# Kernel optimization log

Measured on AMD Instinct MI355X. Metric: run time of the kernel, lower is better.

## Reference

```python
"""Hybrid streaming-encoder trunk: 2 layers of parallel head groups (Hymba-style).

Each layer applies pre-RMSNorm, then ONE combined input projection whose columns
are split between two token-mixer head groups:
  A) multi-scale retention (RetNet), chunkwise-recurrent form, chunk-causal
  B) differential attention (Diff-Transformer) with ALiBi and a block-causal chunk mask
Each group has a SiLU gate path of its own width (Mamba-block style widening).
The gated group outputs are concatenated and sent through ONE output projection,
then added to the residual. 16 learned meta tokens are prepended, and a final
RMSNorm is applied. The meta tokens are dropped from the output.

Inputs:  x (BATCH, SEQ, D_MODEL) float32 plus per-layer parameters stacked on a
         leading DEPTH axis.
Output:  (BATCH, SEQ, D_MODEL)
"""
import jax, jax.numpy as jnp
from jax import lax
import numpy as np

D_MODEL = 2048
BATCH = 4
SEQ = 2048
DEPTH = 2

CHUNK = 64
N_META = 16
FRONT_PAD = CHUNK - N_META
Q_BLOCK = 128
EPS = 1e-6

RET_WIDTH = D_MODEL // 2
RET_DV = 128
RET_HEADS = RET_WIDTH // RET_DV
RET_DK = 128
RET_QK = RET_HEADS * RET_DK

DIFF_WIDTH = D_MODEL // 2
DIFF_DH = 64
DIFF_DV = 2 * DIFF_DH
DIFF_HEADS = DIFF_WIDTH // DIFF_DV
DIFF_QK = DIFF_HEADS * 2 * DIFF_DH

MIX_WIDTH = RET_WIDTH + DIFF_WIDTH
IN_SIZES = [RET_QK, RET_QK, RET_WIDTH, RET_WIDTH, DIFF_QK, DIFF_QK, DIFF_WIDTH, DIFF_WIDTH]
IN_WIDTH = sum(IN_SIZES)


def rms_norm(x, g):
    xf = x.astype(jnp.float32)
    y = xf * lax.rsqrt(jnp.mean(xf * xf, axis=-1, keepdims=True) + EPS)
    return (y * g).astype(x.dtype)


def head_layer_norm(o, g):
    B, L, H, E = o.shape
    of = o.astype(jnp.float32)
    mu = jnp.mean(of, axis=-1, keepdims=True)
    var = jnp.mean((of - mu) ** 2, axis=-1, keepdims=True)
    y = ((of - mu) * lax.rsqrt(var + EPS)).reshape(B, L, H * E)
    return (y * g).astype(o.dtype)


def head_rms_norm(o, g):
    B, L, H, E = o.shape
    of = o.astype(jnp.float32)
    y = (of * lax.rsqrt(jnp.mean(of * of, axis=-1, keepdims=True) + EPS)).reshape(B, L, H * E)
    return (y * g).astype(o.dtype)


def retention(q, k, v, valid):
    B, L, H, DK = q.shape
    DV = v.shape[-1]
    N = L // CHUNK
    log_g = jnp.log(1.0 - 2.0 ** (-5.0 - jnp.arange(H, dtype=jnp.float32)))
    k = k * (valid[None, :, None, None].astype(k.dtype) * (DK ** -0.5))
    qc = q.reshape(B, N, CHUNK, H, DK)
    kc = k.reshape(B, N, CHUNK, H, DK)
    vc = v.reshape(B, N, CHUNK, H, DV)
    idx = jnp.arange(CHUNK, dtype=jnp.float32)
    dist = jnp.abs(idx[:, None] - idx[None, :])
    dmat = jnp.exp(log_g[:, None, None] * dist).astype(v.dtype)
    s = jnp.einsum('bnthd,bnshd->bnhts', qc, kc) * dmat
    intra = jnp.einsum('bnhts,bnshe->bnthe', s, vc)
    zeta = jnp.exp(log_g[:, None] * (CHUNK - 1 - idx)[None, :]).astype(v.dtype)
    kv = jnp.einsum('bnshd,hs,bnshe->bnhde', kc, zeta, vc)
    chunk_decay = jnp.exp(log_g * CHUNK).astype(v.dtype)[None, :, None, None]

    def step(state, kv_n):
        return chunk_decay * state + kv_n, state

    init = jnp.zeros((B, H, DK, DV), kv.dtype)
    _, prev = lax.scan(step, init, jnp.moveaxis(kv, 1, 0))
    prev = jnp.moveaxis(prev, 0, 1)
    xi = jnp.exp(log_g[:, None] * (idx + 1.0)[None, :]).astype(v.dtype)
    cross = jnp.einsum('bnthd,bnhde,ht->bnthe', qc, prev, xi)
    return (intra + cross).reshape(B, L, H, DV)


def diff_attention(q, k, v, valid, lam):
    B, L, H, _, DH = q.shape
    nb = L // Q_BLOCK
    slopes = 2.0 ** (-8.0 * jnp.arange(1, H + 1, dtype=jnp.float32) / H)
    kpos = jnp.arange(L)
    kchunk = kpos // CHUNK
    qb_all = jnp.moveaxis(q.reshape(B, nb, Q_BLOCK, H, 2, DH), 1, 0)
    starts = jnp.arange(nb, dtype=jnp.int32) * Q_BLOCK
    scale = DH ** -0.5

    def block(args):
        qb, start = args
        qpos = start + jnp.arange(Q_BLOCK, dtype=jnp.int32)
        dist = jnp.abs(qpos[:, None] - kpos[None, :]).astype(jnp.float32)
        bias = -slopes[:, None, None] * dist
        allowed = (kchunk[None, :] <= (qpos // CHUNK)[:, None]) & valid[None, :]
        s = jnp.einsum('bqhcd,bkhcd->bhcqk', qb, k).astype(jnp.float32) * scale
        s = jnp.where(allowed[None, None, None], s + bias[None, :, None], -jnp.inf)
        p = jax.nn.softmax(s, axis=-1)
        a = p[:, :, 0] - lam * p[:, :, 1]
        return jnp.einsum('bhqk,bkhe->bqhe', a.astype(v.dtype), v)

    o = lax.map(block, (qb_all, starts))
    return jnp.moveaxis(o, 0, 1).reshape(B, L, H, v.shape[-1])


def hybrid_layer(h, valid, g_norm, w_in, w_out, g_ret, g_diff, lq1, lk1, lq2, lk2, lam_init):
    B, L, _ = h.shape
    u = rms_norm(h, g_norm)
    proj = u @ w_in
    offs = np.cumsum(IN_SIZES)[:-1].tolist()
    rq, rk, rv, rgate, dq, dk, dv, dgate = jnp.split(proj, offs, axis=-1)
    r = retention(rq.reshape(B, L, RET_HEADS, RET_DK), rk.reshape(B, L, RET_HEADS, RET_DK),
                  rv.reshape(B, L, RET_HEADS, RET_DV), valid)
    r = head_layer_norm(r, g_ret) * jax.nn.silu(rgate)
    lam = (jnp.exp(jnp.sum(lq1.astype(jnp.float32) * lk1.astype(jnp.float32)))
           - jnp.exp(jnp.sum(lq2.astype(jnp.float32) * lk2.astype(jnp.float32))) + lam_init)
    d = diff_attention(dq.reshape(B, L, DIFF_HEADS, 2, DIFF_DH), dk.reshape(B, L, DIFF_HEADS, 2, DIFF_DH),
                       dv.reshape(B, L, DIFF_HEADS, DIFF_DV), valid, lam)
    d = head_rms_norm(d, g_diff) * (1.0 - lam_init) * jax.nn.silu(dgate)
    y = jnp.concatenate([r, d], axis=-1) @ w_out
    return h + y


def setup_inputs(seed: int = 0) -> dict:
    key = jax.random.key(seed)
    ks = jax.random.split(key, 13)
    f32 = jnp.float32
    return {
        'x': jax.random.normal(ks[0], (BATCH, SEQ, D_MODEL), f32),
        'meta_tokens': jax.random.normal(ks[1], (N_META, D_MODEL), f32),
        'norm_g': 1.0 + 0.01 * jax.random.normal(ks[2], (DEPTH, D_MODEL), f32),
        'w_in': jax.random.normal(ks[3], (DEPTH, D_MODEL, IN_WIDTH), f32) * D_MODEL ** -0.5,
        'w_out': jax.random.normal(ks[4], (DEPTH, MIX_WIDTH, D_MODEL), f32) * MIX_WIDTH ** -0.5,
        'ret_norm_g': 1.0 + 0.01 * jax.random.normal(ks[5], (DEPTH, RET_WIDTH), f32),
        'diff_norm_g': 1.0 + 0.01 * jax.random.normal(ks[6], (DEPTH, DIFF_WIDTH), f32),
        'lambda_q1': 0.1 * jax.random.normal(ks[7], (DEPTH, DIFF_DH), f32),
        'lambda_k1': 0.1 * jax.random.normal(ks[8], (DEPTH, DIFF_DH), f32),
        'lambda_q2': 0.1 * jax.random.normal(ks[9], (DEPTH, DIFF_DH), f32),
        'lambda_k2': 0.1 * jax.random.normal(ks[10], (DEPTH, DIFF_DH), f32),
        'final_norm_g': 1.0 + 0.01 * jax.random.normal(ks[11], (D_MODEL,), f32),
    }


def reference(x, meta_tokens, norm_g, w_in, w_out, ret_norm_g, diff_norm_g,
              lambda_q1, lambda_k1, lambda_q2, lambda_k2, final_norm_g):
    B, S, D = x.shape
    total = CHUNK + S
    Lp = -(-total // Q_BLOCK) * Q_BLOCK
    meta = jnp.broadcast_to(meta_tokens[None].astype(x.dtype), (B, N_META, D))
    h = jnp.concatenate([jnp.zeros((B, FRONT_PAD, D), x.dtype), meta, x,
                         jnp.zeros((B, Lp - total, D), x.dtype)], axis=1)
    pos = jnp.arange(Lp)
    valid = (pos >= FRONT_PAD) & (pos < total)
    for i in range(DEPTH):
        lam_init = 0.8 - 0.6 * float(np.exp(-0.3 * i))
        h = hybrid_layer(h, valid, norm_g[i], w_in[i], w_out[i], ret_norm_g[i], diff_norm_g[i],
                         lambda_q1[i], lambda_k1[i], lambda_q2[i], lambda_k2[i], lam_init)
    h = rms_norm(h, final_norm_g)
    return h[:, CHUNK:CHUNK + S]
```

## Files before the change

kernel.hip:

```cpp
#include <hip/hip_runtime.h>
#include <hip/hip_cooperative_groups.h>
#include <cstdio>
namespace cg = cooperative_groups;

typedef unsigned short bf16_t;
typedef short bf16x8 __attribute__((ext_vector_type(8)));
typedef short s16x4 __attribute__((ext_vector_type(4)));
typedef float f32x4 __attribute__((ext_vector_type(4)));
typedef float f32x2 __attribute__((ext_vector_type(2)));
typedef unsigned u32x4 __attribute__((ext_vector_type(4)));
typedef unsigned u32x2 __attribute__((ext_vector_type(2)));
typedef __bf16 bf16x2_t __attribute__((ext_vector_type(2)));
#define DI __device__ __forceinline__
#define LAS __attribute__((address_space(3)))
#define MFMA16(a, b, c) __builtin_amdgcn_mfma_f32_16x16x32_bf16((a), (b), (c), 0, 0, 0)

constexpr int LROW = 2112;
constexpr int MROWS = 4 * LROW;
constexpr int DM = 2048;
constexpr int NIN = 8192;
constexpr int NCH = 33;
constexpr float LOG2E = 1.4426950408889634f;
constexpr int SMEM_BYTES = 147456 + 64;

// ... 193 lines not shown
#define XB_TMO      128
#define XB_XCNT(j)  (256  + 64 * (j))
#define XB_XSUB(j)  (1280 + 64 * (j))
#define XB_XGEN(j)  (2304 + 64 * (j))
#define XB_TOP      3328
#define XB_TOPGEN   3392
#define XCD_BAR_WORDS 3456
#define XB_SPIN_CAP (1u << 18)
DI unsigned xb_ld(unsigned* p) { return __hip_atomic_load(p, __ATOMIC_RELAXED, __HIP_MEMORY_SCOPE_AGENT); }
DI unsigned xb_add(unsigned* p, unsigned v) { return __hip_atomic_fetch_add(p, v, __ATOMIC_RELAXED, __HIP_MEMORY_SCOPE_AGENT); }
DI unsigned xb_xcc_id() { return (unsigned)__builtin_amdgcn_s_getreg((3 << 11) | 20) & 0xFu; }
#define XB_SPIN(cond, bar) do { unsigned _sp = 0; while (cond) { __builtin_amdgcn_s_sleep(1); \
    if ((++_sp & 255u) == 0u) { if (xb_ld(&(bar)[XB_TMO])) break; if (_sp > XB_SPIN_CAP) { atomicAdd(&(bar)[XB_TMO], 1u); break; } } } } while (0)
struct XcdBarrier { unsigned* bar; unsigned x; volatile LAS unsigned* st; };
DI XcdBarrier xcd_barrier_post(unsigned* bar, volatile LAS unsigned* st) {
  XcdBarrier b; b.bar = bar; b.x = xb_xcc_id(); b.st = st;
  if (threadIdx.x == 0) (void)xb_add(&bar[XB_XCNT(b.x)], 1u);
  return b;
}
DI void xcd_barrier_complete(unsigned* bar, unsigned x, unsigned& nloc, unsigned& nx) {
  const unsigned G = gridDim.x * gridDim.y * gridDim.z;
  unsigned sum, cnt, mine, sp = 0u;
  for (;;) {
    sum = 0u; cnt = 0u; mine = 0u;
#pragma unroll
    for (unsigned j = 0; j < 16; ++j) { const unsigned c = xb_ld(&bar[XB_XCNT(j)]); sum += c; cnt += (c > 0u) ? 1u : 0u; mine = (j == x) ? c : mine; }
    if (sum == G) break;
    __builtin_amdgcn_s_sleep(1);
    if ((++sp & 255u) == 0u) { if (xb_ld(&bar[XB_TMO])) break; if (sp > XB_SPIN_CAP) { atomicAdd(&bar[XB_TMO], 1u); break; } }
  }
  nloc = mine > 0u ? mine : 1u; nx = cnt > 0u ? cnt : 1u;
}
DI void xcd_barrier(const XcdBarrier& b) {
  asm volatile("s_waitcnt vmcnt(0)" ::: "memory");
  __syncthreads();
  if (threadIdx.x == 0) {
    unsigned* bar = b.bar;
    __builtin_amdgcn_s_waitcnt(0);
    unsigned nloc = b.st[0], nx = b.st[1];
    if (nloc == 0u) { xcd_barrier_complete(bar, b.x, nloc, nx); b.st[0] = nloc; b.st[1] = nx; }
    const unsigned old = xb_add(&bar[XB_XSUB(b.x)], 1u);
    const unsigned gen = old / nloc;
    if (old + 1u == (gen + 1u) * nloc) {
      __builtin_amdgcn_fence(__ATOMIC_RELEASE, "agent");
      asm volatile("s_waitcnt vmcnt(0)" ::: "memory");
      const unsigned og = xb_add(&bar[XB_TOP], 1u);
      const unsigned tg = og / nx;
      if (og + 1u == (tg + 1u) * nx) xb_add(&bar[XB_TOPGEN], 1u);
      else XB_SPIN(xb_ld(&bar[XB_TOPGEN]) == tg, bar);
      __builtin_amdgcn_fence(__ATOMIC_ACQUIRE, "agent");
      xb_add(&bar[XB_XGEN(b.x)], 1u);
      asm volatile("s_waitcnt vmcnt(0)" ::: "memory");
    } else {
      XB_SPIN(xb_ld(&bar[XB_XGEN(b.x)]) == gen, bar);
      __builtin_amdgcn_fence(__ATOMIC_ACQUIRE, "agent");
      asm volatile("s_waitcnt vmcnt(0)" ::: "memory");
    }
  }
  __syncthreads();
}

DI void tile_map(int wgid, int nM, int nN, int& pm, int& pn) {
  const int nwg = nM * nN;
  { int q = nwg / 8, r = nwg % 8, xcd = wgid % 8, off = wgid / 8; wgid = (xcd < r ? xcd * (q + 1) : r * (q + 1) + (xcd - r) * q) + off; }
  const int nig = 8 * nN, gid = wgid / nig, fm = gid * 8, gsz = min(nM - fm, 8);
  pm = fm + ((wgid % nig) % gsz); pn = (wgid % nig) / gsz;
}

struct Sched1 {
  const bf16_t* hb; const bf16_t* W; int ubeg, uend;
  DI bool next(int i, Unit& u) const {
    const int U = ubeg + i * (int)gridDim.x + (int)blockIdx.x; if (U >= uend) return false;
    int pm, pn;
    if (U < 928) tile_map(U, 29, 32, pm, pn);
    else if (U < 1024) { const int q = U - 928, c = q % 24; pm = 29 + q / 24; pn = c < 12 ? c : c + 4; }
    else { const int q = U - 1024, g = q & 7; pm = 29 + (q >> 3); pn = g < 4 ? 12 + g : 24 + g; }
    u.mt = pm; u.nt = pn; u.k0 = 0; u.nkt = 32; const int g = pn >> 2; u.tr = (g == 1 || g == 2 || g == 6) ? 1 : 0; return true;
  }
  DI const char* pa(const Unit& u) const { return u.tr ? (const char*)W + (size_t)u.nt * TSTEP : (const char*)hb + (size_t)u.mt * TSTEP; }
  DI const char* pb(const Unit& u) const { return u.tr ? (const char*)hb + (size_t)u.mt * TSTEP : (const char*)W + (size_t)u.nt * TSTEP; }
};
struct Sched2 {
  const bf16_t* mix; const bf16_t* W;
  DI bool next(int i, Unit& u) const {
    const int U = i * (int)gridDim.x + (int)blockIdx.x; if (U >= 256 + 64) return false;
    if (U < 256) { int pm, pn; tile_map(U, 32, 8, pm, pn); u.mt = pm; u.nt = pn; u.tr = 0; u.k0 = 0; u.nkt = 32; }
    else { const int j = U - 256; u.mt = 32; u.nt = j >> 3; u.tr = 1 + (j & 7); u.k0 = (j & 7) * 256; u.nkt = 4; }
    return true;
  }
  DI const char* pa(const Unit& u) const { return (const char*)mix + (size_t)u.mt * TSTEP + (size_t)u.k0 * 2; }
  DI const char* pb(const Unit& u) const { return (const char*)W + (size_t)u.nt * TSTEP + (size_t)u.k0 * 2; }
};

DI void acc_zero(f32x4 (&acc)[2][2][4][2]) {
#pragma unroll
  for (int a = 0; a < 2; ++a)
#pragma unroll
    for (int b = 0; b < 2; ++b)
#pragma unroll
      for (int m = 0; m < 4; ++m)
#pragma unroll
        for (int n = 0; n < 2; ++n) acc[a][b][m][n] = (f32x4){0.f, 0.f, 0.f, 0.f};
}
struct Epi1 {
  bf16_t* proj; bf16_t* T; const float* ss;
  DI void init(f32x4 (&acc)[2][2][4][2], const Unit&, int, int, int, int) const { acc_zero(acc); }
  DI void operator()(const f32x4 (&acc)[2][2][4][2], const Unit& u, int wr, int wc, int fr, int fq) const {
    const int g = u.nt >> 2;
    if (!u.tr) {
      const float sc = (g == 4) ? 0.125f * LOG2E : 1.f;
      const int n0 = u.nt * 256 + wc * 32 + fq * 8;
#pragma unroll
      for (int ai = 0; ai < 2; ++ai)
#pragma unroll
        for (int mi = 0; mi < 4; ++mi) {
          const int m = u.mt * 256 + ai * 128 + wr * 64 + mi * 16 + fr;
          const float rs = rsqrtf(ss[m] * (1.f / 2048.f) + 1e-6f) * sc;
          bf16_t* rowp = proj + (size_t)m * NIN + n0;
#pragma unroll
          for (int bj = 0; bj < 2; ++bj) {
            const f32x4 a = acc[ai][bj][mi][0], c = acc[ai][bj][mi][1];
            const u32x4 o = {pk2(a[0] * rs, a[1] * rs), pk2(a[2] * rs, a[3] * rs), pk2(c[0] * rs, c[1] * rs), pk2(c[2] * rs, c[3] * rs)};
            *(u32x4*)(rowp + bj * 128) = o;
          }
        }
    } else {
      const int tbase = (g == 1 ? 0 : (g == 2 ? 1024 : 2048)) - g * 1024;
#pragma unroll
      for (int bj = 0; bj < 2; ++bj) {
        const int m8 = u.mt * 256 + bj * 128 + wc * 32 + fq * 8;
        const int b = m8 / LROW, pos = m8 - b * LROW;
        const f32x4 q0 = *(const f32x4*)(ss + m8), q1 = *(const f32x4*)(ss + m8 + 4);
        float rs[8];
#pragma unroll
        for (int j = 0; j < 4; ++j) { rs[j] = rsqrtf(q0[j] * (1.f / 2048.f) + 1e-6f); rs[4 + j] = rsqrtf(q1[j] * (1.f / 2048.f) + 1e-6f); }
        if (g == 1) {
#pragma unroll
          for (int j = 0; j < 8; ++j) rs[j] = (pos + j >= 48) ? rs[j] * 0.08838834764831845f : 0.f;
        }
#pragma unroll
        for (int ai = 0; ai < 2; ++ai)
#pragma unroll
          for (int mi = 0; mi < 4; ++mi) {
            const int col = u.nt * 256 + ai * 128 + wr * 64 + mi * 16 + fr;
            const f32x4 a = acc[ai][bj][mi][0], c = acc[ai][bj][mi][1];
            float v[8] = {a[0] * rs[0], a[1] * rs[1], a[2] * rs[2], a[3] * rs[3], c[0] * rs[4], c[1] * rs[5], c[2] * rs[6], c[3] * rs[7]};
            if (g == 1) {
              const int hh = (col - 1024) >> 7;
              const float l2g = log2f(1.f - exp2f(-5.f - (float)hh));
              const int pz = 63 - (pos & 63);
#pragma unroll
              for (int j = 0; j < 8; ++j) v[j] *= exp2f(l2g * (float)(pz - j));
            }
            const u32x4 o = {pk2(v[0], v[1]), pk2(v[2], v[3]), pk2(v[4], v[5]), pk2(v[6], v[7])};
            *(u32x4*)(T + ((size_t)(b * 3072 + tbase + col)) * LROW + pos) = o;
          }
      }
    }
  }
};
struct Epi2 {
  float* h; float* P2; bf16_t* hb; float* ssn; const float* x; const float* meta;
  DI void init(f32x4 (&acc)[2][2][4][2], const Unit& u, int wr, int wc, int fr, int fq) const {
    if (u.tr) { acc_zero(acc); return; }
    const int n0 = u.nt * 256 + wc * 32 + fq * 8;
#pragma unroll
    for (int ai = 0; ai < 2; ++ai)
#pragma unroll
      for (int mi = 0; mi < 4; ++mi) {
        const int m = u.mt * 256 + ai * 128 + wr * 64 + mi * 16 + fr;
        const float* rowp = h + (size_t)m * DM + n0;
        if (x) { const int b = m / LROW, pos = m - b * LROW; rowp = pos < 48 ? nullptr : (pos < 64 ? meta + (size_t)(pos - 48) * DM : x + ((size_t)b * 2048 + (pos - 64)) * DM) + n0; }
#pragma unroll
        for (int bj = 0; bj < 2; ++bj)
#pragma unroll
          for (int ni = 0; ni < 2; ++ni) acc[ai][bj][mi][ni] = rowp ? *(const f32x4*)(rowp + bj * 128 + ni * 4) : (f32x4){0.f, 0.f, 0.f, 0.f};
      }
  }
  DI void operator()(const f32x4 (&acc)[2][2][4][2], const Unit& u, int wr, int wc, int fr, int fq) const {
    const int n0 = u.nt * 256 + wc * 32 + fq * 8;
#pragma unroll
    for (int ai = 0; ai < 2; ++ai)
#pragma unroll
      for (int mi = 0; mi < 4; ++mi) {
        const int m = u.mt * 256 + ai * 128 + wr * 64 + mi * 16 + fr;
        float* rowp = (u.tr ? P2 + ((size_t)(u.tr - 1) * 256 + (m - 8192)) * DM : h + (size_t)m * DM) + n0;
        float sq = 0.f;
#pragma unroll
        for (int bj = 0; bj < 2; ++bj) {
          const f32x4 a = acc[ai][bj][mi][0], c = acc[ai][bj][mi][1];
          *(f32x4*)(rowp + bj * 128) = a; *(f32x4*)(rowp + bj * 128 + 4) = c;
          if (ssn && !u.tr) {
            sq += a[0] * a[0] + a[1] * a[1] + a[2] * a[2] + a[3] * a[3] + c[0] * c[0] + c[1] * c[1] + c[2] * c[2] + c[3] * c[3];
            const u32x4 o = {pk2(a[0], a[1]), pk2(a[2], a[3]), pk2(c[0], c[1]), pk2(c[2], c[3])};
            *(u32x4*)(hb + (size_t)m * DM + n0 + bj * 128) = o;
          }
        }
        if (ssn && !u.tr) {
          sq += __shfl_xor(sq, 16); sq += __shfl_xor(sq, 32);
          if (fq == 0) unsafeAtomicAdd(ssn + m, sq);
        }
      }
  }
};

DI void gemm1_phase(const Params& p, int l, LAS unsigned char* lds, int ubeg, int uend) {
  Sched1 S{p.hb, p.WinT + (size_t)l * NIN * DM, ubeg, uend}; Epi1 E{p.proj, p.T, p.ss + (size_t)l * MROWS};
  gemm_phase(lds, S, E);
}
DI void gemm2_phase(const Params& p, int l, LAS unsigned char* lds) {
  Sched2 S{p.mix, p.WoutT + (size_t)l * DM * DM}; Epi2 E{p.h, p.P2, p.hb, l == 0 ? p.ss + MROWS : nullptr, l == 0 ? p.x : nullptr, p.meta};
  gemm_phase(lds, S, E);
}

DI void ret_scan_chain(const Params& p, int b, int h, LAS unsigned char* lds, unsigned* done_ctr) {
  constexpr int D = 6;
  const int tid = opaque_tid(), w = __builtin_amdgcn_readfirstlane(tid >> 6), lane = tid & 63, fr = lane & 15, fq = lane >> 4;
  const float l2g = log2f(1.f - exp2f(-5.f - (float)h));
  const float dec64 = exp2f(l2g * 64.f);
  const int sub16 = lds_byte(fr, fq * 8);
  const int fillT = lds_byte(tid >> 3, (tid & 7) * 8);
  const bf16_t* gk = p.T + (size_t)b * 3072 * LROW + (size_t)(h * 128 + (tid >> 3)) * LROW + (tid & 7) * 8;
  u32x4* so = (u32x4*)p.ST + ((size_t)((b * 8 + h) * NCH) * 8 + w) * 256 + lane;
  f32x4 st[8];
#pragma unroll
  for (int i = 0; i < 8; ++i) st[i] = (f32x4){0.f, 0.f, 0.f, 0.f};
  u32x4 ring[D][4];
#define SCAN_LOAD(slot, n) do { const bf16_t* _t = gk + (n) * 64; ring[slot][0] = *(const u32x4*)_t; ring[slot][1] = *(const u32x4*)(_t + (size_t)64 * LROW); \
    ring[slot][2] = *(const u32x4*)(_t + (size_t)1024 * LROW); ring[slot][3] = *(const u32x4*)(_t + (size_t)1088 * LROW); } while (0)
#define SCAN_STORE(n) do { _Pragma("unroll") for (int kd = 0; kd < 4; ++kd) { const f32x4 sa = st[2 * kd], sc = st[2 * kd + 1]; \
    const u32x4 bsu = {pk2(sa[0], sa[1]), pk2(sa[2], sa[3]), pk2(sc[0], sc[1]), pk2(sc[2], sc[3])}; so[(size_t)(n) * 2048 + kd * 64] = bsu; } } while (0)
#pragma unroll
  for (int i = 0; i < D; ++i) SCAN_LOAD(i, i);
#pragma unroll
  for (int n = 0; n < NCH - 1; ++n) {
    const int slot = n % D, bo = (n & 1) * 32768;
    *(LAS u32x4*)(lds + bo + fillT) = ring[slot][0]; *(LAS u32x4*)(lds + bo + fillT + 8192) = ring[slot][1];
    *(LAS u32x4*)(lds + bo + 16384 + fillT) = ring[slot][2]; *(LAS u32x4*)(lds + bo + 16384 + fillT + 8192) = ring[slot][3];
    if (n + D < NCH - 1) SCAN_LOAD(slot, n + D);
    __syncthreads();
    SCAN_STORE(n);
    const bf16x8 vf0 = *(const LAS bf16x8*)(lds + bo + 16384 + w * 2048 + sub16), vf1 = *(const LAS bf16x8*)(lds + bo + 16384 + w * 2048 + 1024 + sub16);
#pragma unroll
    for (int db = 0; db < 8; ++db) {
      st[db] *= dec64;
      const bf16x8 a0 = *(const LAS bf16x8*)(lds + bo + sub16 + db * 2048);
      const bf16x8 a1 = *(const LAS bf16x8*)(lds + bo + sub16 + db * 2048 + 1024);
      st[db] = MFMA16(a0, vf0, st[db]); st[db] = MFMA16(a1, vf1, st[db]);
    }
  }
  SCAN_STORE(NCH - 1);
  asm volatile("s_waitcnt vmcnt(0)" ::: "memory");
  __syncthreads();
  if (threadIdx.x == 0) { __builtin_amdgcn_fence(__ATOMIC_RELEASE, "agent"); asm volatile("s_waitcnt vmcnt(0)" ::: "memory"); xb_add(done_ctr, 1u); }
#undef SCAN_LOAD
#undef SCAN_STORE
}

DI void retention_items(const Params& p, int l, LAS unsigned char* lds, int first, int stride, int count) {
  constexpr int QS = 0, KS = 16384, VTS = 49152, PS = 65536, OS = 73728;
  const int tid = opaque_tid(), w = __builtin_amdgcn_readfirstlane(tid >> 6), lane = tid & 63, fr = lane & 15, fq = lane >> 4;
  const int sub16 = lds_byte(fr, fq * 8), sub8a = lds_byte(fr, fq * 4), sub8b = lds_byte(fr, fq * 4 + 16);
  const int dq = (tid & 15) * 8;
  const int fillQ = (dq >> 6) * 8192 + lds_byte(tid >> 4, dq & 63);
  const int fillT = lds_byte(tid >> 3, (tid & 7) * 8);
  const int sb = w & 3, tb0 = (w >> 2) * 2;
  const int kbase = KS + sb * 2048 + sub16, qbase = QS + tb0 * 2048 + sub16;
  const int pbase = PS + tb0 * 2048 + (sb >> 1) * 1024 + ((sb & 1) ? sub8b : sub8a);
  const int vbase = VTS + w * 2048 + sub16;
  const int obase = OS + ((fq * 4) * 132 + w * 16 + fr) * 4;
  const int nbase = OS + ((tid >> 3) * 132 + (tid & 7) * 16) * 4;
  u32x4 pq0, pq1, pk0, pk1, pv0, pv1, ns0, ns1, ns2, ns3, ng0, ng1;
#define RET_GLOAD(it) do { const int _bh = (it) / NCH, _n = (it) - _bh * NCH, _b = _bh >> 3, _h = _bh & 7; \
    const bf16_t* _q = p.proj + ((size_t)_b * LROW + _n * 64 + (tid >> 4)) * NIN + _h * 128 + dq; \
    const bf16_t* _t = p.T + ((size_t)_b * 3072 + 1024 + _h * 128 + (tid >> 3)) * LROW + _n * 64 + (tid & 7) * 8; \
    pq0 = *(const u32x4*)_q; pq1 = *(const u32x4*)(_q + (size_t)32 * NIN); pk0 = *(const u32x4*)(_t - (size_t)1024 * LROW); pk1 = *(const u32x4*)(_t - (size_t)960 * LROW); \
    pv0 = *(const u32x4*)_t; pv1 = *(const u32x4*)(_t + (size_t)64 * LROW); \
    const u32x4* _sp = (const u32x4*)p.ST + ((size_t)(it) * 8 + w) * 256 + lane; ns0 = _sp[0]; ns1 = _sp[64]; ns2 = _sp[128]; ns3 = _sp[192]; \
    const bf16_t* _gp = p.proj + ((size_t)_b * LROW + _n * 64 + (tid >> 3)) * NIN + 3072 + _h * 128 + (tid & 7) * 16; \
    ng0 = *(const u32x4*)_gp; ng1 = *(const u32x4*)(_gp + 8); } while (0)
  int it = first;
  const int iend = first + stride * count;
  if (it < iend) RET_GLOAD(it);
  for (; it < iend; it += stride) {
    const int bh = it / NCH, n = it - bh * NCH, b = bh >> 3, h = bh & 7;
    const float l2g = log2f(1.f - exp2f(-5.f - (float)h));
    *(LAS u32x4*)(lds + QS + fillQ) = pq0; *(LAS u32x4*)(lds + QS + fillQ + 4096) = pq1;
    {
      const int d0 = tid >> 3, s0 = (tid & 7) * 8;
#pragma unroll
      for (int i = 0; i < 2; ++i) {
        const u32x4 kv = i ? pk1 : pk0;
        const int d = d0 + 64 * i, ko = KS + (d >> 6) * 8192;
#pragma unroll
        for (int j = 0; j < 8; ++j) {
          const unsigned wv = kv[j >> 1];
          *(LAS bf16_t*)(lds + ko + lds_byte(s0 + j, d & 63)) = (bf16_t)((j & 1) ? (wv >> 16) : (wv & 0xffffu));
        }
      }
    }
    *(LAS u32x4*)(lds + VTS + fillT) = pv0; *(LAS u32x4*)(lds + VTS + fillT + 8192) = pv1;
    const u32x4 sf0 = ns0, sf1 = ns1, sf2 = ns2, sf3 = ns3, g0 = ng0, g1 = ng1;
    __syncthreads();
    if (it + stride < iend) RET_GLOAD(it + stride);
    const size_t row = (size_t)b * LROW + n * 64 + (tid >> 3);
    {
      f32x4 s0 = {0.f, 0.f, 0.f, 0.f}, s1 = {0.f, 0.f, 0.f, 0.f};
#pragma unroll
      for (int ks = 0; ks < 4; ++ks) {
        const int off = (ks >> 1) * 8192 + (ks & 1) * 1024;
        const bf16x8 a = *(const LAS bf16x8*)(lds + kbase + off);
        const bf16x8 b0 = *(const LAS bf16x8*)(lds + qbase + off);
        const bf16x8 b1 = *(const LAS bf16x8*)(lds + qbase + off + 2048);
        s0 = MFMA16(a, b0, s0); s1 = MFMA16(a, b1, s1);
      }
      const int srow = sb * 16 + fq * 4;
#pragma unroll
      for (int i = 0; i < 2; ++i) {
        const f32x4 sv = i ? s1 : s0;
        const int t = (tb0 + i) * 16 + fr;
        const float v0 = sv[0] * EXP2(l2g * (fabsf((float)(t - srow)) - (float)(63 - srow))), v1 = sv[1] * EXP2(l2g * (fabsf((float)(t - srow - 1)) - (float)(62 - srow)));
        const float v2 = sv[2] * EXP2(l2g * (fabsf((float)(t - srow - 2)) - (float)(61 - srow))), v3 = sv[3] * EXP2(l2g * (fabsf((float)(t - srow - 3)) - (float)(60 - srow)));
        const u32x2 o = {pk2(v0, v1), pk2(v2, v3)};
        *(LAS u32x2*)(lds + pbase + i * 2048) = o;
      }
    }
    __syncthreads();
    {
      const bf16x8 vf0 = *(const LAS bf16x8*)(lds + vbase), vf1 = *(const LAS bf16x8*)(lds + vbase + 1024);
      f32x4 o[4], cr[4];
#pragma unroll
      for (int tb = 0; tb < 4; ++tb) {
        o[tb] = (f32x4){0.f, 0.f, 0.f, 0.f}; cr[tb] = (f32x4){0.f, 0.f, 0.f, 0.f};
        const bf16x8 a0 = *(const LAS bf16x8*)(lds + PS + sub16 + tb * 2048);
        const bf16x8 a1 = *(const LAS bf16x8*)(lds + PS + sub16 + tb * 2048 + 1024);
        o[tb] = MFMA16(a0, vf0, o[tb]); o[tb] = MFMA16(a1, vf1, o[tb]);
      }
#pragma unroll
      for (int kd = 0; kd < 4; ++kd) {
        const bf16x8 bsv = __builtin_bit_cast(bf16x8, kd == 0 ? sf0 : (kd == 1 ? sf1 : (kd == 2 ? sf2 : sf3)));
#pragma unroll
        for (int tb = 0; tb < 4; ++tb) {
          const int off = QS + (kd >> 1) * 8192 + (tb * 2 + (kd & 1)) * 1024;
          const s16x4 lo = *(const LAS s16x4*)(lds + off + sub8a);
          const s16x4 hi = *(const LAS s16x4*)(lds + off + sub8b);
          const bf16x8 a = __builtin_shufflevector(lo, hi, 0, 1, 2, 3, 4, 5, 6, 7);
          cr[tb] = MFMA16(a, bsv, cr[tb]);
        }
      }
#pragma unroll
      for (int tb = 0; tb < 4; ++tb)
#pragma unroll
        for (int j = 0; j < 4; ++j) o[tb][j] += EXP2(l2g * (float)(tb * 16 + fq * 4 + j + 1)) * cr[tb][j];
#pragma unroll
      for (int tb = 0; tb < 4; ++tb)
#pragma unroll
        for (int j = 0; j < 4; ++j) *(LAS float*)(lds + obase + (tb * 16 + j) * 528) = o[tb][j];
    }
    __syncthreads();
    {
      const int seg = tid & 7;
      const f32x4 x0 = *(const LAS f32x4*)(lds + nbase), x1 = *(const LAS f32x4*)(lds + nbase + 16), x2 = *(const LAS f32x4*)(lds + nbase + 32), x3 = *(const LAS f32x4*)(lds + nbase + 48);
      f32x4 xs = x0 + x1 + x2 + x3;
      float sum = xs[0] + xs[1] + xs[2] + xs[3];
      sum += __shfl_xor(sum, 1); sum += __shfl_xor(sum, 2); sum += __shfl_xor(sum, 4);
      const float mu = sum * (1.f / 128.f);
      const f32x4 d0 = x0 - mu, d1 = x1 - mu, d2 = x2 - mu, d3 = x3 - mu;
      const f32x4 q = d0 * d0 + d1 * d1 + d2 * d2 + d3 * d3;
      float vs = q[0] + q[1] + q[2] + q[3];
      vs += __shfl_xor(vs, 1); vs += __shfl_xor(vs, 2); vs += __shfl_xor(vs, 4);
      const float rn = rsqrtf(vs * (1.f / 128.f) + 1e-6f);
      const float* gr = p.ret_g + l * 1024 + h * 128 + seg * 16;
      const f32x4 w0 = *(const f32x4*)gr, w1 = *(const f32x4*)(gr + 4), w2 = *(const f32x4*)(gr + 8), w3 = *(const f32x4*)(gr + 12);
      uint4 oa, ob;
      oa.x = pk2(d0[0] * rn * w0[0] * silu(bflo(g0[0])), d0[1] * rn * w0[1] * silu(bfhi(g0[0])));
      oa.y = pk2(d0[2] * rn * w0[2] * silu(bflo(g0[1])), d0[3] * rn * w0[3] * silu(bfhi(g0[1])));
      oa.z = pk2(d1[0] * rn * w1[0] * silu(bflo(g0[2])), d1[1] * rn * w1[1] * silu(bfhi(g0[2])));
      oa.w = pk2(d1[2] * rn * w1[2] * silu(bflo(g0[3])), d1[3] * rn * w1[3] * silu(bfhi(g0[3])));
      ob.x = pk2(d2[0] * rn * w2[0] * silu(bflo(g1[0])), d2[1] * rn * w2[1] * silu(bfhi(g1[0])));
      ob.y = pk2(d2[2] * rn * w2[2] * silu(bflo(g1[1])), d2[3] * rn * w2[3] * silu(bfhi(g1[1])));
      ob.z = pk2(d3[0] * rn * w3[0] * silu(bflo(g1[2])), d3[1] * rn * w3[1] * silu(bfhi(g1[2])));
      ob.w = pk2(d3[2] * rn * w3[2] * silu(bflo(g1[3])), d3[3] * rn * w3[3] * silu(bfhi(g1[3])));
      bf16_t* mp = p.mix + row * DM + h * 128 + seg * 16;
      *(uint4*)mp = oa; *(uint4*)(mp + 8) = ob;
    }
  }
#undef RET_GLOAD
}

DI void diff_pv(LAS unsigned char* lds, int vgb, const bf16x8 (&pfr)[2][2], f32x4 (&o)[2][8], int sub8a, int sub8b) {
  __builtin_amdgcn_s_setprio(1);
#pragma unroll
  for (int eb = 0; eb < 8; ++eb)
#pragma unroll
    for (int kp = 0; kp < 2; ++kp) {
      const s16x4 lo = *(const LAS s16x4*)(lds + vgb + (eb * 2 + kp) * 1024 + sub8a);
      const s16x4 hi = *(const LAS s16x4*)(lds + vgb + (eb * 2 + kp) * 1024 + sub8b);
      const bf16x8 a = __builtin_shufflevector(lo, hi, 0, 1, 2, 3, 4, 5, 6, 7);
      o[0][eb] = MFMA16(a, pfr[0][kp], o[0][eb]);
      o[1][eb] = MFMA16(a, pfr[1][kp], o[1][eb]);
    }
  __builtin_amdgcn_s_setprio(0);
}
DI void diff_tile(bool general, LAS unsigned char* lds, int kfb, const bf16x8 (&qf)[2][2], f32x4 (&o)[2][8], bf16x8 (&pfr)[2][2], float& m0, float& m1, float& l0, float& l1,
                  const f32x4 (&cj)[4], float slope2, int kt, int qrow, int fq) {
  f32x4 s[2][4];
#pragma unroll
  for (int kb = 0; kb < 4; ++kb) {
    const f32x4 init = cj[kb];
    const bf16x8 a0 = *(const LAS bf16x8*)(lds + kfb + (kb * 2) * 1024);
    const bf16x8 a1 = *(const LAS bf16x8*)(lds + kfb + (kb * 2 + 1) * 1024);
    s[0][kb] = MFMA16(a0, qf[0][0], init); s[1][kb] = MFMA16(a0, qf[1][0], init);
    s[0][kb] = MFMA16(a1, qf[0][1], s[0][kb]); s[1][kb] = MFMA16(a1, qf[1][1], s[1][kb]);
  }
  const float tconst = slope2 * (float)(kt * 64);
#pragma unroll
  for (int rb = 0; rb < 2; ++rb) {
    if (general) {
      const int qrel = qrow + rb * 16 - kt * 64;
      const float ms2 = -2.f * slope2;
#pragma unroll
      for (int kb = 0; kb < 4; ++kb)
#pragma unroll
        for (int j = 0; j < 4; ++j) {
          const int kl = kb * 16 + fq * 4 + j;
          float v = s[rb][kb][j] + ms2 * (float)max(kl - qrel, 0);
          if (kt == 0 && kl < 48) v = -INFINITY;
          s[rb][kb][j] = v;
        }
    }
    float mx = fmaxf(fmaxf(s[rb][0][0], s[rb][0][1]), fmaxf(s[rb][0][2], s[rb][0][3]));
#pragma unroll
    for (int kb = 1; kb < 4; ++kb) mx = fmaxf(fmaxf(mx, fmaxf(s[rb][kb][0], s[rb][kb][1])), fmaxf(s[rb][kb][2], s[rb][kb][3]));
    mx = xmax32(xmax16(mx));
    const float mloc = (rb ? m1 : m0) - tconst;
    const float mnew = fmaxf(mloc, mx);
    const float alpha = EXP2(mloc - mnew);
    float rsum = 0.f;
#pragma unroll
    for (int kb = 0; kb < 4; ++kb)
#pragma unroll
      for (int j = 0; j < 4; ++j) { const float pv = EXP2(s[rb][kb][j] - mnew); s[rb][kb][j] = pv; rsum += pv; }
    if (rb) { l1 = l1 * alpha + rsum; m1 = mnew + tconst; } else { l0 = l0 * alpha + rsum; m0 = mnew + tconst; }
    if (__any(alpha != 1.f)) {
#pragma unroll
      for (int eb = 0; eb < 8; ++eb) o[rb][eb] *= alpha;
    }
#pragma unroll
    for (int kp = 0; kp < 2; ++kp) {
      const f32x4 sa = s[rb][2 * kp], sc = s[rb][2 * kp + 1];
      const u32x4 pbu = {pk2(sa[0], sa[1]), pk2(sa[2], sa[3]), pk2(sc[0], sc[1]), pk2(sc[2], sc[3])};
      pfr[rb][kp] = __builtin_bit_cast(bf16x8, pbu);
    }
  }
}

DI void diff_item(const Params& p, int l, int b, int h, int pi, float lam, float lam_init, LAS unsigned char* lds) {
  const int tid = opaque_tid(), w = __builtin_amdgcn_readfirstlane(tid >> 6), lane = tid & 63, fr = lane & 15, fq = lane >> 4;
  const int c = w & 1, rgq = w >> 1, qc = 2 * pi + (rgq >> 1);
  const bool active = qc <= 32;
  const int ktmax = min(2 * pi + 1, 32);
  const int sub16 = lds_byte(fr, fq * 8), sub8a = lds_byte(fr, fq * 4), sub8b = lds_byte(fr, fq * 4 + 16);
  const bf16_t* projb = p.proj + (size_t)b * LROW * NIN;
  const int qrow = qc * 64 + (rgq & 1) * 32 + fr;
  bf16x8 qf[2][2];
#pragma unroll
  for (int rb = 0; rb < 2; ++rb)
#pragma unroll
    for (int ks = 0; ks < 2; ++ks)
      qf[rb][ks] = active ? *(const bf16x8*)(projb + (size_t)(qrow + rb * 16) * NIN + 4096 + h * 128 + c * 64 + ks * 32 + fq * 8) : (bf16x8){0, 0, 0, 0, 0, 0, 0, 0};
  float m0 = -INFINITY, m1 = -INFINITY, l0 = 0.f, l1 = 0.f;
  f32x4 o[2][8];
#pragma unroll
  for (int rb = 0; rb < 2; ++rb)
#pragma unroll
    for (int eb = 0; eb < 8; ++eb) o[rb][eb] = (f32x4){0.f, 0.f, 0.f, 0.f};
  const float slope2 = exp2f(-(float)(h + 1)) * LOG2E;
  f32x4 cj[4];
#pragma unroll
  for (int kb = 0; kb < 4; ++kb)
#pragma unroll
    for (int j = 0; j < 4; ++j) cj[kb][j] = slope2 * (float)(kb * 16 + fq * 4 + j);
  const int cd = (tid & 15) * 8;
  const int fillK = (cd >> 6) * 8192 + lds_byte(tid >> 4, cd & 63);
  const int fillV = 32768 + lds_byte(tid >> 3, (tid & 7) * 8);
  const bf16_t* gk = projb + (size_t)(tid >> 4) * NIN + 5120 + h * 128 + cd;
  const bf16_t* gv = p.T + (size_t)b * 3072 * LROW + (size_t)(2048 + h * 128 + (tid >> 3)) * LROW + (tid & 7) * 8;
  u32x4 pk0, pk1, pv0, pv1;
#define DIFF_GLOAD(kt) do { const bf16_t* _k = gk + (size_t)(kt) * 64 * NIN; const bf16_t* _v = gv + (kt) * 64; \
    pk0 = *(const u32x4*)_k; pk1 = *(const u32x4*)(_k + (size_t)32 * NIN); pv0 = *(const u32x4*)_v; pv1 = *(const u32x4*)(_v + (size_t)64 * LROW); } while (0)
#define DIFF_FILL(kb_, vs_) do { *(LAS u32x4*)(lds + (kb_) + fillK) = pk0; *(LAS u32x4*)(lds + (kb_) + fillK + 4096) = pk1; \
    *(LAS u32x4*)(lds + (vs_) + fillV) = pv0; *(LAS u32x4*)(lds + (vs_) + fillV + 8192) = pv1; } while (0)
  DIFF_GLOAD(0);
  DIFF_FILL(0, 0);
  __syncthreads();
  if (ktmax >= 1) DIFF_GLOAD(1);
  const int kfb0 = c * 8192 + sub16;
  const bool stag = (w >> 2) != 0;
  bf16x8 pfr[2][2];
  int vs = 0;
  for (int kt = 0; kt <= ktmax; ++kt) {
    const int kb = (kt & 1) * 16384;
    const int vsn = vs == 32768 ? 0 : vs + 16384;
    if (kt + 1 <= ktmax) { DIFF_FILL(16384 - kb, vsn); if (kt + 2 <= ktmax) DIFF_GLOAD(kt + 2); }
    if (active && kt <= qc) {
      if (stag && kt > 0) diff_pv(lds, 32768 + (vs == 0 ? 32768 : vs - 16384), pfr, o, sub8a, sub8b);
      diff_tile(kt == 0 || kt == qc, lds, kfb0 + kb, qf, o, pfr, m0, m1, l0, l1, cj, slope2, kt, qrow, fq);
      if (!stag) diff_pv(lds, 32768 + vs, pfr, o, sub8a, sub8b);
    }
    vs = vsn;
    __syncthreads();
  }
  if (active && stag) { const int lastslot = (qc % 3) * 16384; diff_pv(lds, 32768 + lastslot, pfr, o, sub8a, sub8b); }
#undef DIFF_GLOAD
#undef DIFF_FILL
  l0 += __shfl_xor(l0, 16); l0 += __shfl_xor(l0, 32);
  l1 += __shfl_xor(l1, 16); l1 += __shfl_xor(l1, 32);
  const int xb = 81920 + rgq * 16384 + lane * 4;
  if (c == 1 && active) {
#pragma unroll
    for (int rb = 0; rb < 2; ++rb) {
      const float inv = lam / (rb ? l1 : l0);
#pragma unroll
      for (int eb = 0; eb < 8; ++eb)
#pragma unroll
        for (int j = 0; j < 4; ++j) *(LAS float*)(lds + xb + ((rb * 8 + eb) * 4 + j) * 256) = o[rb][eb][j] * inv;
    }
  }
  if (tid == 0) { unsigned sp = 0; while (xb_ld(p.ctr + 32 + l) < 32u && ++sp < (1u << 22)) __builtin_amdgcn_s_sleep(2); }
  __syncthreads();
  __builtin_amdgcn_fence(__ATOMIC_ACQUIRE, "agent");
  if (c == 0 && active) {
#pragma unroll
    for (int rb = 0; rb < 2; ++rb) {
      const float inv = 1.f / (rb ? l1 : l0);
      float ss = 0.f;
#pragma unroll
      for (int eb = 0; eb < 8; ++eb)
#pragma unroll
        for (int j = 0; j < 4; ++j) { const float d = o[rb][eb][j] * inv - *(const LAS float*)(lds + xb + ((rb * 8 + eb) * 4 + j) * 256); o[rb][eb][j] = d; ss += d * d; }
      ss += __shfl_xor(ss, 16); ss += __shfl_xor(ss, 32);
      const float rn = rsqrtf(ss * (1.f / 128.f) + 1e-6f) * (1.f - lam_init);
      const size_t row = (size_t)b * LROW + qrow + rb * 16;
#pragma unroll
      for (int eb = 0; eb < 8; ++eb) {
        const int e0 = h * 128 + eb * 16 + fq * 4;
        const uint2 gu = *(const uint2*)(p.proj + row * NIN + 7168 + e0);
        const float4 gg = *(const float4*)(p.diff_g + l * 1024 + e0);
        const float y0 = o[rb][eb][0] * rn * gg.x * silu(bflo(gu.x)), y1 = o[rb][eb][1] * rn * gg.y * silu(bfhi(gu.x));
        const float y2 = o[rb][eb][2] * rn * gg.z * silu(bflo(gu.y)), y3 = o[rb][eb][3] * rn * gg.w * silu(bfhi(gu.y));
        uint2 ov; ov.x = pk2(y0, y1); ov.y = pk2(y2, y3);
        *(uint2*)(p.mix + row * DM + 1024 + e0) = ov;
      }
    }
  }
}

DI void mixer_phase(const Params& p, int l, LAS unsigned char* lds) {
  volatile LAS int* s_item = (volatile LAS int*)(lds + 147456);
  const float lam = p.lam[l];
  const float lam_init = 0.8f - 0.6f * expf(-0.3f * (float)l);
  for (int c = (int)blockIdx.x - 32; c >= 0 && c < 32; c += (int)gridDim.x) ret_scan_chain(p, c >> 3, c & 7, lds, p.ctr + 34 + l);
  const int xcd = blockIdx.x & 7;
  for (;;) {
    if (threadIdx.x == 0) *s_item = (int)atomicAdd(p.ctr + l * 8 + xcd, 1u);
    __syncthreads();
    const int it = *s_item;
    __syncthreads();
    if (it >= 68 + 22) break;
    if (it < 48 || it >= 70) {
      const int ai = it < 48 ? it : it - 22;
      const int bh = 4 * xcd + (ai & 3);
      diff_item(p, l, bh >> 3, bh & 7, 16 - (ai >> 2), lam, lam_init, lds);
    } else {
      if (threadIdx.x == 0) { unsigned sp = 0; while ((xb_ld(p.ctr + 34 + l) < 32u || xb_ld(p.ctr + 32 + l) < 32u) && ++sp < (1u << 22)) __builtin_amdgcn_s_sleep(2); }
      __syncthreads();
      __builtin_amdgcn_fence(__ATOMIC_ACQUIRE, "agent");
      retention_items(p, l, lds, xcd + 48 * (it - 48), 8, 6);
      __syncthreads();
    }
  }
}

__global__ void __launch_bounds__(512) hymba_megakernel(Params p_unused) {
  cg::grid_group grid = cg::this_grid();
  extern __shared__ __attribute__((aligned(16))) char smem[];
  LAS unsigned char* lds = (LAS unsigned char*)smem;
  volatile LAS unsigned* xst = (volatile LAS unsigned*)(lds + 147456 + 16);
  if (threadIdx.x == 0) { xst[0] = 0u; xst[1] = 0u; }
  __syncthreads();
  XcdBarrier xb;
  { const Params p = load_params(); xb = xcd_barrier_post(p.bar, xst); }
  { const Params p = load_params(); prep_weights(p, lds, 0, 1792, blockIdx.x, gridDim.x, true); }
  { const Params p = load_params(); rownorm<0>(p); }
  grid.sync();
  for (int l = 0; l < 2; ++l) {
    { const Params p = load_params(); gemm1_phase(p, l, lds, 0, 1024); }
    xcd_barrier(xb);
    if (blockIdx.x < 32) {
      const Params p = load_params();
      gemm1_phase(p, l, lds, 1024, 1056);
      if (threadIdx.x == 0) {
        int nl = 0; for (int U = 1024 + (int)blockIdx.x; U < 1056; U += (int)gridDim.x) ++nl;
        __builtin_amdgcn_fence(__ATOMIC_RELEASE, "agent");
        asm volatile("s_waitcnt vmcnt(0)" ::: "memory");
        xb_add(p.ctr + 32 + l, (unsigned)nl);
      }
    }
    { const Params p = load_params(); mixer_phase(p, l, lds); }
    xcd_barrier(xb);
    { const Params p = load_params(); gemm2_phase(p, l, lds); }
    if (l == 0) { const Params p = load_params(); if (gridDim.x > 64) { if (blockIdx.x >= 64) prep_weights(p, lds, 1792, 2560, blockIdx.x - 64, gridDim.x - 64, false); } else prep_weights(p, lds, 1792, 2560, blockIdx.x, gridDim.x, false); }
    xcd_barrier(xb);
    if (l == 0) { { const Params p = load_params(); rownorm<1>(p); } xcd_barrier(xb); }
    else { const Params p = load_params(); rownorm<2>(p); }
  }
}

extern "C" void kernel_launch(void* const* d_in, const int* in_sizes, int n_in, void* d_out, int out_size, void* d_ws, size_t ws_size, hipStream_t stream) {
  static int grid_blocks = 0;
  if (!grid_blocks) {
    int dev = 0, cus = 0, per_cu = 0;
    hipGetDevice(&dev);
    hipDeviceGetAttribute(&cus, hipDeviceAttributeMultiprocessorCount, dev);
    hipFuncSetAttribute((const void*)hymba_megakernel, hipFuncAttributeMaxDynamicSharedMemorySize, SMEM_BYTES);
    hipOccupancyMaxActiveBlocksPerMultiprocessor(&per_cu, hymba_megakernel, 512, SMEM_BYTES);
    if (per_cu < 1) per_cu = 1;
    if (per_cu > 1) per_cu = 1;
    grid_blocks = cus * per_cu;
  }
  Params p{};
  p.x = (const float*)d_in[0]; p.meta = (const float*)d_in[1]; p.norm_g = (const float*)d_in[2]; p.w_in = (const float*)d_in[3];
  p.w_out = (const float*)d_in[4]; p.ret_g = (const float*)d_in[5]; p.diff_g = (const float*)d_in[6];
  p.lq1 = (const float*)d_in[7]; p.lk1 = (const float*)d_in[8]; p.lq2 = (const float*)d_in[9]; p.lk2 = (const float*)d_in[10];
  p.fin_g = (const float*)d_in[11];
  p.out = (float*)d_out;
  char* ws = (char*)d_ws; size_t off = 0;
  auto take = [&](size_t bytes) { char* r = ws + off; off += (bytes + 255) & ~(size_t)255; return r; };
  p.ctr = (unsigned*)take(256);
  p.bar = (unsigned*)take((size_t)XCD_BAR_WORDS * 4);
  p.ss = (float*)take((size_t)2 * MROWS * 4);
  p.lam = (float*)take(256);
  p.WinT = (bf16_t*)take((size_t)2 * NIN * DM * 2);
  p.WoutT = (bf16_t*)take((size_t)2 * DM * DM * 2);
  p.h = (float*)take((size_t)MROWS * DM * 4);
  p.hb = (bf16_t*)take((size_t)MROWS * DM * 2);
  p.proj = (bf16_t*)take((size_t)MROWS * NIN * 2);
  p.T = (bf16_t*)take((size_t)4 * 3072 * LROW * 2);
  p.mix = (bf16_t*)take((size_t)MROWS * DM * 2);
  p.ST = (bf16_t*)take((size_t)32 * NCH * 32768);
  p.P2 = (float*)take((size_t)8 * 256 * DM * 4);
  hipMemsetAsync(p.ctr, 0, 256 + (size_t)XCD_BAR_WORDS * 4 + (size_t)2 * MROWS * 4, stream);
  void* args[] = {&p};
  hipError_t e = hipLaunchCooperativeKernel((void*)hymba_megakernel, dim3(grid_blocks), dim3(512), args, SMEM_BYTES, stream);
  if (e != hipSuccess) fprintf(stderr, "cooperative launch failed: %s (grid %d)\n", hipGetErrorString(e), grid_blocks);
}
```

Baseline: 1.207 ms.

## Permute key order in transposed buffers so PV operands load as single 16-byte reads

The in-projection epilogue now writes the transposed V/K buffer (T) with a within-32 position permutation. The retention K staging and P-fragment addressing, plus the diff-attention K/V fill indices, are remapped to match it. As a result the diff-attention PV step reads each MFMA A operand with one 16-byte LDS load instead of two 8-byte loads plus a shuffle. The cost is split 8-byte global stores in the epilogue and more complex fill addressing.

```diff
diff --git a/kernel.hip b/kernel.hip
--- a/kernel.hip
+++ b/kernel.hip
@@ -369,8 +369,9 @@
 #pragma unroll
               for (int j = 0; j < 8; ++j) v[j] *= exp2f(l2g * (float)(pz - j));
             }
-            const u32x4 o = {pk2(v[0], v[1]), pk2(v[2], v[3]), pk2(v[4], v[5]), pk2(v[6], v[7])};
-            *(u32x4*)(T + ((size_t)(b * 3072 + tbase + col)) * LROW + pos) = o;
+            bf16_t* tp = T + ((size_t)(b * 3072 + tbase + col)) * LROW + (pos & ~31) + 16 * ((pos >> 3) & 1) + 4 * ((pos >> 4) & 1);
+            const u32x2 o0 = {pk2(v[0], v[1]), pk2(v[2], v[3])}, o1 = {pk2(v[4], v[5]), pk2(v[6], v[7])};
+            *(u32x2*)tp = o0; *(u32x2*)(tp + 8) = o1;
           }
       }
     }
@@ -483,7 +484,7 @@
   const int fillT = lds_byte(tid >> 3, (tid & 7) * 8);
   const int sb = w & 3, tb0 = (w >> 2) * 2;
   const int kbase = KS + sb * 2048 + sub16, qbase = QS + tb0 * 2048 + sub16;
-  const int pbase = PS + tb0 * 2048 + (sb >> 1) * 1024 + ((sb & 1) ? sub8b : sub8a);
+  const int pbase = PS + tb0 * 2048 + (sb >> 1) * 1024 + lds_byte(fr, fq * 8 + 4 * (sb & 1));
   const int vbase = VTS + w * 2048 + sub16;
   const int obase = OS + ((fq * 4) * 132 + w * 16 + fr) * 4;
   const int nbase = OS + ((tid >> 3) * 132 + (tid & 7) * 16) * 4;
@@ -512,7 +513,8 @@
 #pragma unroll
         for (int j = 0; j < 8; ++j) {
           const unsigned wv = kv[j >> 1];
-          *(LAS bf16_t*)(lds + ko + lds_byte(s0 + j, d & 63)) = (bf16_t)((j & 1) ? (wv >> 16) : (wv & 0xffffu));
+          const int st = (s0 & 32) + 16 * (j >> 2) + 4 * ((s0 >> 3) & 3) + (j & 3);
+          *(LAS bf16_t*)(lds + ko + lds_byte(st, d & 63)) = (bf16_t)((j & 1) ? (wv >> 16) : (wv & 0xffffu));
         }
       }
     }
@@ -605,15 +607,13 @@
 #undef RET_GLOAD
 }
 
-DI void diff_pv(LAS unsigned char* lds, int vgb, const bf16x8 (&pfr)[2][2], f32x4 (&o)[2][8], int sub8a, int sub8b) {
+DI void diff_pv(LAS unsigned char* lds, int vgb, const bf16x8 (&pfr)[2][2], f32x4 (&o)[2][8], int sub16) {
   __builtin_amdgcn_s_setprio(1);
 #pragma unroll
   for (int eb = 0; eb < 8; ++eb)
 #pragma unroll
     for (int kp = 0; kp < 2; ++kp) {
-      const s16x4 lo = *(const LAS s16x4*)(lds + vgb + (eb * 2 + kp) * 1024 + sub8a);
-      const s16x4 hi = *(const LAS s16x4*)(lds + vgb + (eb * 2 + kp) * 1024 + sub8b);
-      const bf16x8 a = __builtin_shufflevector(lo, hi, 0, 1, 2, 3, 4, 5, 6, 7);
+      const bf16x8 a = *(const LAS bf16x8*)(lds + vgb + (eb * 2 + kp) * 1024 + sub16);
       o[0][eb] = MFMA16(a, pfr[0][kp], o[0][eb]);
       o[1][eb] = MFMA16(a, pfr[1][kp], o[1][eb]);
     }
@@ -698,11 +698,12 @@
   for (int kb = 0; kb < 4; ++kb)
 #pragma unroll
     for (int j = 0; j < 4; ++j) cj[kb][j] = slope2 * (float)(kb * 16 + fq * 4 + j);
-  const int cd = (tid & 15) * 8;
-  const int fillK = (cd >> 6) * 8192 + lds_byte(tid >> 4, cd & 63);
-  const int fillV = 32768 + lds_byte(tid >> 3, (tid & 7) * 8);
-  const bf16_t* gk = projb + (size_t)(tid >> 4) * NIN + 5120 + h * 128 + cd;
-  const bf16_t* gv = p.T + (size_t)b * 3072 * LROW + (size_t)(2048 + h * 128 + (tid >> 3)) * LROW + (tid & 7) * 8;
+  const int kkey = ((tid >> 5) & 15) * 2 + ((tid >> 2) & 1), cd = ((tid >> 4) & 1) * 64 + ((tid >> 3) & 1) * 32 + (tid & 3) * 8;
+  const int ve = ((tid >> 4) & 31) * 2 + ((tid >> 2) & 1), vk0 = ((tid >> 3) & 1) * 32 + (tid & 3) * 8;
+  const int fillK = (cd >> 6) * 8192 + lds_byte(kkey, cd & 63);
+  const int fillV = 32768 + lds_byte(ve, vk0);
+  const bf16_t* gk = projb + (size_t)kkey * NIN + 5120 + h * 128 + cd;
+  const bf16_t* gv = p.T + (size_t)b * 3072 * LROW + (size_t)(2048 + h * 128 + ve) * LROW + vk0;
   u32x4 pk0, pk1, pv0, pv1;
 #define DIFF_GLOAD(kt) do { const bf16_t* _k = gk + (size_t)(kt) * 64 * NIN; const bf16_t* _v = gv + (kt) * 64; \
     pk0 = *(const u32x4*)_k; pk1 = *(const u32x4*)(_k + (size_t)32 * NIN); pv0 = *(const u32x4*)_v; pv1 = *(const u32x4*)(_v + (size_t)64 * LROW); } while (0)
@@ -721,14 +722,14 @@
     const int vsn = vs == 32768 ? 0 : vs + 16384;
     if (kt + 1 <= ktmax) { DIFF_FILL(16384 - kb, vsn); if (kt + 2 <= ktmax) DIFF_GLOAD(kt + 2); }
     if (active && kt <= qc) {
-      if (stag && kt > 0) diff_pv(lds, 32768 + (vs == 0 ? 32768 : vs - 16384), pfr, o, sub8a, sub8b);
+      if (stag && kt > 0) diff_pv(lds, 32768 + (vs == 0 ? 32768 : vs - 16384), pfr, o, sub16);
       diff_tile(kt == 0 || kt == qc, lds, kfb0 + kb, qf, o, pfr, m0, m1, l0, l1, cj, slope2, kt, qrow, fq);
-      if (!stag) diff_pv(lds, 32768 + vs, pfr, o, sub8a, sub8b);
+      if (!stag) diff_pv(lds, 32768 + vs, pfr, o, sub16);
     }
     vs = vsn;
     __syncthreads();
   }
-  if (active && stag) { const int lastslot = (qc % 3) * 16384; diff_pv(lds, 32768 + lastslot, pfr, o, sub8a, sub8b); }
+  if (active && stag) { const int lastslot = (qc % 3) * 16384; diff_pv(lds, 32768 + lastslot, pfr, o, sub16); }
 #undef DIFF_GLOAD
 #undef DIFF_FILL
   l0 += __shfl_xor(l0, 16); l0 += __shfl_xor(l0, 32);
```

After: 1.159 ms. 1.04x faster.
